# Kernel tuning notes

Measured on AMD Instinct MI355X. Metric: run time of the kernel, lower is better.

Reference implementation:

```python
import math
import jax
import jax.numpy as jnp
from jax import lax

D_MODEL = 2048
BATCH = 2
SEQ = 8192
DEPTH = 2
DEC_BATCH = 16
DEC_SEQ = 16
PAST_LEN = 2048

CHUNK = 64
QBLOCK = 128
N_A_LAYERS = DEPTH // 2
N_B_LAYERS = DEPTH - N_A_LAYERS
GDN_HEAD_K = 128
GDN_HEAD_V = 128
GDN_K_HEADS = D_MODEL // 128
GDN_V_HEADS = 2 * GDN_K_HEADS
GDN_QK_W = GDN_K_HEADS * GDN_HEAD_K
GDN_V_W = GDN_V_HEADS * GDN_HEAD_V
GDN_QKV_W = 2 * GDN_QK_W + GDN_V_W
GDN_IN_W = GDN_QKV_W + GDN_V_W + 2 * GDN_V_HEADS
GDN_CONV = 4
DIFF_HEAD_DIM = 128
DIFF_HEADS = D_MODEL // 256
DIFF_QK_W = 2 * DIFF_HEADS * DIFF_HEAD_DIM
DIFF_V_W = DIFF_HEADS * 2 * DIFF_HEAD_DIM
DIFF_SUBLN_EPS = 1e-5
NUM_BUCKETS = 32
MAX_DISTANCE = 128
D_FF = 11 * D_MODEL // 4
FFN_CONV = 3
NORM_EPS = 1e-6
NEG_INF = -1e30


def _rmsnorm(x, g, eps=NORM_EPS):
    xf = x.astype(jnp.float32)
    y = xf * lax.rsqrt(jnp.mean(xf * xf, axis=-1, keepdims=True) + eps)
    return (y * g.astype(jnp.float32)).astype(x.dtype)


def _l2norm(x):
    return x * lax.rsqrt(jnp.sum(x * x, axis=-1, keepdims=True) + 1e-6)


def _causal_dwconv(x, w, buf):
    L = x.shape[1]
    width = w.shape[0]
    xp = jnp.concatenate([buf.astype(x.dtype), x], axis=1)
    y = xp[:, 0:L] * w[0]
    for i in range(1, width):
        y = y + xp[:, i:i + L] * w[i]
    return y, xp[:, xp.shape[1] - (width - 1):]


def _gated_delta_rule(q, k, v, g, beta, S0):
    B, L, H, DK = q.shape
    DV = v.shape[-1]
    c = min(CHUNK, L)
    n = L // c

    def blk(t):
        return jnp.moveaxis(t.reshape((B, n, c, H) + t.shape[3:]), 3, 2)

    q, k, v, g, beta = blk(q), blk(k), blk(v), blk(g), blk(beta)
    G = jnp.cumsum(g, axis=-1)
    idx = jnp.arange(c)
    incl = idx[:, None] >= idx[None, :]
    strict = idx[:, None] > idx[None, :]
    dec_incl = jnp.exp(jnp.where(incl, G[..., :, None] - G[..., None, :], -jnp.inf))
    dec_strict = jnp.where(strict, dec_incl, 0.0)
    A = beta[..., :, None] * jnp.einsum('bnhid,bnhjd->bnhij', k, k) * dec_strict
    eye = jnp.eye(c, dtype=jnp.float32)
    rhs = jnp.concatenate([beta[..., None] * v, (beta * jnp.exp(G))[..., None] * k], axis=-1)
    sol = lax.linalg.triangular_solve(A + eye, rhs, left_side=True, lower=True, unit_diagonal=True)
    u_v, w = sol[..., :DV], sol[..., DV:]
    P = jnp.einsum('bnhid,bnhjd->bnhij', q, k) * dec_incl
    q_g = q * jnp.exp(G)[..., None]
    k_d = k * jnp.exp(G[..., -1:] - G)[..., None]
    g_last = jnp.exp(G[..., -1])

    def step(S, xs):
        u_v_c, w_c, P_c, q_g_c, k_d_c, g_last_c = xs
        u = u_v_c - jnp.einsum('bhck,bhkv->bhcv', w_c, S)
        o = jnp.einsum('bhck,bhkv->bhcv', q_g_c, S) + jnp.einsum('bhij,bhjv->bhiv', P_c, u)
        S = g_last_c[..., None, None] * S + jnp.einsum('bhck,bhcv->bhkv', k_d_c, u)
        return S, o

    xs = tuple(jnp.moveaxis(t, 1, 0) for t in (u_v, w, P, q_g, k_d, g_last))
    S, o = lax.scan(step, S0, xs)
    o = jnp.transpose(o, (1, 0, 3, 2, 4)).reshape(B, L, H, DV)
    return o, S


def _gdn_mixer(xn, S0, conv_buf, w_in, w_conv, a_log, dt_bias, out_norm, w_out):
    B, L, _ = xn.shape
    proj = xn @ w_in
    o0 = GDN_QKV_W
    o1 = o0 + GDN_V_W
    o2 = o1 + GDN_V_HEADS
    qkv, z, b, a = proj[..., :o0], proj[..., o0:o1], proj[..., o1:o2], proj[..., o2:]
    qkv, new_buf = _causal_dwconv(qkv, w_conv, conv_buf)
    qkv = jax.nn.silu(qkv).astype(jnp.float32)
    rep = GDN_V_HEADS // GDN_K_HEADS
    q = _l2norm(qkv[..., :GDN_QK_W].reshape(B, L, GDN_K_HEADS, GDN_HEAD_K)) * (GDN_HEAD_K ** -0.5)
    k = _l2norm(qkv[..., GDN_QK_W:2 * GDN_QK_W].reshape(B, L, GDN_K_HEADS, GDN_HEAD_K))
    q = jnp.repeat(q, rep, axis=2)
    k = jnp.repeat(k, rep, axis=2)
    v = qkv[..., 2 * GDN_QK_W:].reshape(B, L, GDN_V_HEADS, GDN_HEAD_V)
    beta = jax.nn.sigmoid(b.astype(jnp.float32))
    g = -jnp.exp(a_log.astype(jnp.float32)) * jax.nn.softplus(a.astype(jnp.float32) + dt_bias.astype(jnp.float32))
    o, S = _gated_delta_rule(q, k, v, g, beta, S0.astype(jnp.float32))
    o = _rmsnorm(o, out_norm) * jax.nn.silu(z.astype(jnp.float32)).reshape(B, L, GDN_V_HEADS, GDN_HEAD_V)
    y = o.reshape(B, L, GDN_V_W).astype(xn.dtype) @ w_out
    return y, S.astype(xn.dtype), new_buf


def _conv_ffn(xn, buf, w_up, w_conv, b_conv, w_down):
    u, new_buf = _causal_dwconv(xn @ w_up, w_conv, buf)
    u = u + b_conv
    gate, val = u[..., :D_FF], u[..., D_FF:]
    return (jax.nn.silu(gate) * val) @ w_down, new_buf


def _t5_bucket(rel):
    half = NUM_BUCKETS // 2
    exact = half // 2
    n = jnp.abs(rel)
    large = exact + (jnp.log(jnp.maximum(n, 1).astype(jnp.float32) / exact)
                     / math.log(MAX_DISTANCE / exact) * (half - exact)).astype(jnp.int32)
    large = jnp.minimum(large, half - 1)
    return jnp.where(rel > 0, half, 0) + jnp.where(n < exact, n, large)


def _diff_core(q, k, v, q_pos, k_pos, rel_bias, lam):
    logits = jnp.einsum('bqhmd,bkhmd->bhmqk', q, k, preferred_element_type=jnp.float32) * (DIFF_HEAD_DIM ** -0.5)
    bias = rel_bias[_t5_bucket(k_pos[None, :] - q_pos[:, None])].astype(jnp.float32)
    bias = jnp.transpose(bias, (2, 0, 1))[None, :, None]
    visible = (k_pos[None, :] // CHUNK) <= (q_pos[:, None] // CHUNK)
    p = jax.nn.softmax(jnp.where(visible, logits + bias, NEG_INF), axis=-1)
    wts = p[:, :, 0] - lam * p[:, :, 1]
    return jnp.einsum('bhqk,bkhe->bqhe', wts.astype(v.dtype), v)


def _attend_blocks(q, k, v, q_pos, k_pos, rel_bias, lam):
    B, L = q.shape[:2]
    nb = L // QBLOCK
    qb = jnp.swapaxes(q.reshape((B, nb, QBLOCK) + q.shape[2:]), 0, 1)
    pb = q_pos.reshape(nb, QBLOCK)
    ob = lax.map(lambda t: _diff_core(t[0], k, v, t[1], k_pos, rel_bias, lam), (qb, pb))
    return jnp.swapaxes(ob, 0, 1).reshape((B, L) + ob.shape[3:])


def _diff_mixer(xn, k_all, v_all, q_pos, k_pos, w_q, lq1, lk1, lq2, lk2, sub_norm, w_o, rel_bias, lam_init, sweep):
    B, L, _ = xn.shape
    q = (xn @ w_q).reshape(B, L, DIFF_HEADS, 2, DIFF_HEAD_DIM)
    k = k_all.reshape(B, k_all.shape[1], DIFF_HEADS, 2, DIFF_HEAD_DIM)
    f32 = jnp.float32
    lam = (jnp.exp(jnp.sum(lq1.astype(f32) * lk1.astype(f32)))
           - jnp.exp(jnp.sum(lq2.astype(f32) * lk2.astype(f32))) + lam_init)
    if sweep:
        o = _attend_blocks(q, k, v_all, q_pos, k_pos, rel_bias, lam)
    else:
        o = _diff_core(q, k, v_all, q_pos, k_pos, rel_bias, lam)
    o = _rmsnorm(o, sub_norm, eps=DIFF_SUBLN_EPS) * (1.0 - lam_init)
    return o.reshape(B, L, DIFF_V_W) @ w_o


def _trunk(x, pos0, st_gdn, st_gdn_conv, st_ffn_conv, cache_k, cache_v, p):
    B, L, _ = x.shape
    fresh = cache_k is None
    q_pos = pos0 + jnp.arange(L, dtype=jnp.int32)
    new_S, new_gconv, new_fconv = [], [], []
    k_sh = None
    v_sh = None
    h = x
    for layer in range(DEPTH):
        if layer < N_A_LAYERS:
            i = layer
            S0 = jnp.zeros((B, GDN_V_HEADS, GDN_HEAD_K, GDN_HEAD_V), x.dtype) if fresh else st_gdn[i]
            cb = jnp.zeros((B, GDN_CONV - 1, GDN_QKV_W), x.dtype) if fresh else st_gdn_conv[i]
            o, S, cb_new = _gdn_mixer(_rmsnorm(h, p['a_norm'][i]), S0, cb, p['a_w_in'][i], p['a_w_conv'][i],
                                      p['a_log'][i], p['a_dt_bias'][i], p['a_out_norm'][i], p['a_w_out'][i])
            h = h + o
            new_S.append(S)
            new_gconv.append(cb_new)
        else:
            j = layer - N_A_LAYERS
            lam_init = 0.8 - 0.6 * math.exp(-0.3 * layer)
            if fresh:
                k_all, v_all, k_pos = k_sh, v_sh, q_pos
            else:
                k_all = jnp.concatenate([cache_k, k_sh], axis=1)
                v_all = jnp.concatenate([cache_v, v_sh], axis=1)
                k_pos = jnp.arange(cache_k.shape[1] + L, dtype=jnp.int32)
            o = _diff_mixer(_rmsnorm(h, p['b_norm'][j]), k_all, v_all, q_pos, k_pos, p['b_w_q'][j],
                            p['b_lam_q1'][j], p['b_lam_k1'][j], p['b_lam_q2'][j], p['b_lam_k2'][j],
                            p['b_sub_norm'][j], p['b_w_o'][j], p['rel_bias'], lam_init, fresh)
            h = h + o
        fb = jnp.zeros((B, FFN_CONV - 1, 2 * D_FF), x.dtype) if fresh else st_ffn_conv[layer]
        o, fb_new = _conv_ffn(_rmsnorm(h, p['f_norm'][layer]), fb, p['f_w_up'][layer], p['f_w_conv'][layer],
                              p['f_b_conv'][layer], p['f_w_down'][layer])
        h = h + o
        new_fconv.append(fb_new)
        if layer == N_A_LAYERS - 1:
            kv = _rmsnorm(h, p['kv_norm']) @ p['w_kv']
            k_sh = kv[..., :DIFF_QK_W].reshape(B, L, 2 * DIFF_HEADS, DIFF_HEAD_DIM)
            v_sh = kv[..., DIFF_QK_W:].reshape(B, L, DIFF_HEADS, 2 * DIFF_HEAD_DIM)
    y = _rmsnorm(h, p['final_norm'])
    return y, jnp.stack(new_S), jnp.stack(new_gconv), jnp.stack(new_fconv), k_sh, v_sh


def setup_inputs(seed: int = 0) -> dict:
    key = jax.random.key(seed)
    ks = iter(list(jax.random.split(key, 48)))
    f32 = jnp.float32

    def nrm(shape, scale):
        return scale * jax.random.normal(next(ks), shape, f32)

    def gain(shape):
        return 1.0 + 0.01 * jax.random.normal(next(ks), shape, f32)

    dt = jnp.exp(jax.random.uniform(next(ks), (N_A_LAYERS, GDN_V_HEADS), f32,
                                    minval=math.log(1e-3), maxval=math.log(0.1)))
    return {
        'x_prompt': nrm((BATCH, SEQ, D_MODEL), 1.0),
        'x_sample': nrm((DEC_BATCH, DEC_SEQ, D_MODEL), 1.0),
        'state_gdn': nrm((N_A_LAYERS, DEC_BATCH, GDN_V_HEADS, GDN_HEAD_K, GDN_HEAD_V), 0.1),
        'state_gdn_conv': nrm((N_A_LAYERS, DEC_BATCH, GDN_CONV - 1, GDN_QKV_W), 1.0),
        'state_ffn_conv': nrm((DEPTH, DEC_BATCH, FFN_CONV - 1, 2 * D_FF), 1.0),
        'cache_k': nrm((DEC_BATCH, PAST_LEN, 2 * DIFF_HEADS, DIFF_HEAD_DIM), 1.0),
        'cache_v': nrm((DEC_BATCH, PAST_LEN, DIFF_HEADS, 2 * DIFF_HEAD_DIM), 1.0),
# ... rest of the reference not shown
```

## Files before the change

### kernel.hip

```cpp
#include <hip/hip_runtime.h>
#include <cstdio>
#include <cstdint>

constexpr int DM = 2048;
constexpr int SEQ = 8192, NB = 2, MP = NB * SEQ;
constexpr int DECB = 16, DECS = 16, MS = DECB * DECS;
constexpr int PAST = 2048;
constexpr int M = MP + MS;
constexpr int QKVW = 8192, VW = 4096, INW = 12352, INWP = 12544;
constexpr int DFF = 5632, UPW = 11264;
constexpr int NITEM_P = NB * 128 * 32, NITEM = NITEM_P + DECB * 32;
constexpr size_t O_Y = 0, O_PGDN = 34078720, O_PGC = 35127296, O_PFC = 35176448, O_PK = 35266560, O_PV = 68820992,
                 O_SGDN = 102375424, O_SGC = 110764032, O_SFC = 111157248, O_SK = 111878144, O_SV = 112402432, O_END = 112926720;
namespace pg8 {
#define PG8_LAS __attribute__((address_space(3)))
typedef unsigned short bf16_t;
typedef short bf16x8 __attribute__((ext_vector_type(8)));
typedef float f32x4 __attribute__((ext_vector_type(4)));
typedef unsigned u32x4 __attribute__((ext_vector_type(4)));
constexpr int BM = 256, BK = 64, HALF = 128, HTB = HALF * BK * 2  , STAGE_BYTES = 8 * HTB, NXCD = 8, WGM = 8;

__host__ __device__ __forceinline__ int lds_byte(int r, int c) { const int st = (r >> 4) * 2 + (c >> 5), rr = r & 15, cc = c & 31, ob = rr * 64 + cc * 2; return st * 1024 + (ob ^ (((ob >> 9) & 1) << 5)); }
__host__ __device__ __forceinline__ void stage_rc(int b, int& R, int& C) { const int st = b / 1024, sb = b % 1024, swz = sb ^ (((sb >> 9) & 1) << 5); R = (st >> 1) * 16 + swz / 64; C = (st & 1) * 32 + (swz % 64) / 2; }
__host__ __device__ __forceinline__ int perm32(int rho) { const int n = rho >> 4, i = rho & 15; return 8 * (i >> 2) + 4 * n + (i & 3); }
// ... 251 lines not shown
static_assert(WS_ACT + (size_t)M * DFF * 2 <= WS_END && WS_ATT + (size_t)M * DM * 2 <= WS_END, "region B");
static_assert((size_t)M * VW * 2 <= (O_SGDN - O_PK) * 4, "ON scratch");
constexpr int CW_BAR = 4096;

constexpr int LDS_BYTES = 159744;
constexpr int LDSCTL_OFF = 158720;
constexpr int NWAVES = 8;

#define GAS __attribute__((address_space(1)))
#define LAS __attribute__((address_space(3)))
#define DI __device__ __forceinline__
typedef unsigned short bf16;
typedef unsigned v4u __attribute__((ext_vector_type(4)));
typedef unsigned v2u __attribute__((ext_vector_type(2)));
typedef float f32x4 __attribute__((ext_vector_type(4)));
typedef float f32x16 __attribute__((ext_vector_type(16)));
typedef short bf16x8 __attribute__((ext_vector_type(8)));
typedef short bf16x4 __attribute__((ext_vector_type(4)));
#define LDS_WAIT() asm volatile("s_waitcnt lgkmcnt(0)" ::: "memory")
#define VM_WAIT() asm volatile("s_waitcnt vmcnt(0)" ::: "memory")
#define MFMA32(a, b, c) __builtin_amdgcn_mfma_f32_32x32x16_bf16((a), (b), (c), 0, 0, 0)
DI unsigned pk2(float lo, float hi) { return pg8::cvt_pk_bf16(lo, hi); }
DI float bf2f(unsigned short b) { return __builtin_bit_cast(float, ((unsigned)b) << 16); }
DI float bflo(unsigned w) { return __builtin_bit_cast(float, w << 16); }
DI float bfhi(unsigned w) { return __builtin_bit_cast(float, w & 0xffff0000u); }
DI void unpack8(const v4u w, float (&f)[8]) { f[0] = bflo(w.x); f[1] = bfhi(w.x); f[2] = bflo(w.y); f[3] = bfhi(w.y); f[4] = bflo(w.z); f[5] = bfhi(w.z); f[6] = bflo(w.w); f[7] = bfhi(w.w); }
DI v4u pack8(const float (&f)[8]) { v4u w; w.x = pk2(f[0], f[1]); w.y = pk2(f[2], f[3]); w.z = pk2(f[4], f[5]); w.w = pk2(f[6], f[7]); return w; }
DI int crow(int r, int hi) { return (r & 3) + 8 * (r >> 2) + 4 * hi; }
DI float wave_sum(float v) {
#pragma unroll
    for (int o = 1; o < 64; o <<= 1) v += __shfl_xor(v, o);
    return v;
}
DI float siluf(float x) { return x / (1.0f + __expf(-x)); }

#define XB_TMO      128
#define XB_XCNT(j)  (256  + 64 * (j))
#define XB_XSUB(j)  (1280 + 64 * (j))
#define XB_XGEN(j)  (2304 + 64 * (j))
#define XB_TOP      3328
#define XB_TOPGEN   3392
#define XCD_BAR_WORDS 3456
#define XB_SPIN_CAP (1u << 18)

__device__ __forceinline__ unsigned xb_ld(unsigned* p)              { return __hip_atomic_load(p, __ATOMIC_RELAXED, __HIP_MEMORY_SCOPE_AGENT); }
__device__ __forceinline__ unsigned xb_add(unsigned* p, unsigned v) { return __hip_atomic_fetch_add(p, v, __ATOMIC_RELAXED, __HIP_MEMORY_SCOPE_AGENT); }
__device__ __forceinline__ unsigned xb_xcc_id() { return (unsigned)__builtin_amdgcn_s_getreg((3 << 11) | 20) & 0xFu; }
#define XB_SPIN(cond, bar) do { unsigned _sp = 0; while (cond) { __builtin_amdgcn_s_sleep(1); \
    if ((++_sp & 255u) == 0u) { if (xb_ld(&(bar)[XB_TMO])) break; if (_sp > XB_SPIN_CAP) { atomicAdd(&(bar)[XB_TMO], 1u); break; } } } } while (0)

struct XcdBarrier {
    unsigned* bar; unsigned x;
    volatile LAS unsigned* st;
};

__device__ __forceinline__ XcdBarrier xcd_barrier_post(unsigned* bar, volatile LAS unsigned* st) {
    XcdBarrier b; b.bar = bar; b.x = xb_xcc_id(); b.st = st;
    if (threadIdx.x == 0) (void)xb_add(&bar[XB_XCNT(b.x)], 1u);
    return b;
}
__device__ __forceinline__ void xcd_barrier_complete(unsigned* bar, unsigned x, unsigned& nloc, unsigned& nx) {
    const unsigned G = gridDim.x * gridDim.y * gridDim.z;
    unsigned sum, cnt, mine, sp = 0u;
    for (;;) {
        sum = 0u; cnt = 0u; mine = 0u;
#pragma unroll
        for (unsigned j = 0; j < 16; ++j) { const unsigned c = xb_ld(&bar[XB_XCNT(j)]); sum += c; cnt += (c > 0u) ? 1u : 0u; mine = (j == x) ? c : mine; }
        if (sum == G) break;
// ... 187 lines not shown
#pragma unroll
            for (int s = 0; s < 8; ++s) { t00 = MFMA32(qf[0][s], kf[0][s], t00); t10 = MFMA32(qf[1][s], kf[0][s], t10); t11 = MFMA32(qf[1][s], kf[1][s], t11); }
            bf16* pp = PP + (size_t)it * 4096;
#pragma unroll
            for (int i = 0; i < 16; ++i) {
                const int r0 = crow(i, hh), r1 = 32 + r0;
                const float G0 = __shfl(G, r0), G1 = __shfl(G, r1);
                const float Gc0 = __shfl(G, c), Gc1 = __shfl(G, 32 + c);
                const float v00 = (r0 >= c) ? t00[i] * __expf(G0 - Gc0) : 0.f;
                const float v10 = t10[i] * __expf(G1 - Gc0);
                const float v11 = (r0 >= c) ? t11[i] * __expf(G1 - Gc1) : 0.f;
                pp[r0 * 64 + c] = (bf16)(pk2(v00, 0.f) & 0xffffu); pp[r0 * 64 + 32 + c] = 0;
                pp[r1 * 64 + c] = (bf16)(pk2(v10, 0.f) & 0xffffu); pp[r1 * 64 + 32 + c] = (bf16)(pk2(v11, 0.f) & 0xffffu);
            }
        }
        LDS_WAIT(); asm volatile("" ::: "memory");
        float T[64];
#pragma unroll
        for (int i = 0; i < 64; ++i) {
            float a = (lane == i) ? 1.0f : 0.f;
#pragma unroll
            for (int j = 0; j < i; ++j) a -= Al[i * 64 + j] * T[j];
            T[i] = a;
            asm volatile("" ::: "memory");
        }
        bf16* tp = TP + (size_t)it * 4096;
#pragma unroll
        for (int i = 0; i < 64; ++i) tp[i * 64 + lane] = (bf16)(pk2(T[i] * bt, 0.f) & 0xffffu);
        EG[(size_t)it * 64 + lane] = __expf(G); DL[(size_t)it * 64 + lane] = __expf(Glast - G);
        if (lane == 0) GL[it] = __expf(Glast);
        LDS_WAIT(); asm volatile("" ::: "memory");
    }
}
constexpr int SC_K = 0, SC_KDT = 17408, SC_Q = 35840, SC_RT = 53248, SC_TP = 71680, SC_P = 80896, SC_ST = 90112, SC_UT = 124928, SC_EG = 143360, SC_DL = 143616, SC_OS = SC_Q;
constexpr int LDK = 272, LDT = 144;
DI f32x16 mma_rows(f32x16 acc, const LAS unsigned char* arow, const LAS unsigned char* brow, int ksteps) {
    for (int s = 0; s < ksteps; ++s) acc = MFMA32(*(const LAS bf16x8*)(arow + 32 * s), *(const LAS bf16x8*)(brow + 32 * s), acc);
    return acc;
}
DI void scan_chain(Frame& F, const bool samp, const int b, const int h) {
    const int tid = F.tid, w = F.wave, lane = F.lane, c = lane & 31, hh = lane >> 5;
    LAS unsigned char* lds = F.lds;
    const bf16* QN = (const bf16*)(F.ws + WS_QN); const bf16* KN = (const bf16*)(F.ws + WS_KN); const bf16* VV = (const bf16*)(F.ws + WS_VV);
    const bf16* TP = (const bf16*)(F.ws + WS_TP); const bf16* PP = (const bf16*)(F.ws + WS_PP); const bf16* Z = (const bf16*)(F.ws + WS_Z);
    const float* EG = (const float*)(F.ws + WS_EG); const float* DL = (const float*)(F.ws + WS_DL); const float* GL = (const float*)(F.ws + WS_GL);
    bf16* ON = (bf16*)(F.out + O_PK);
    const int nsteps = samp ? 1 : 128, nv = samp ? 16 : 64, kh = h >> 1;
    const int dvt = w & 3, dk0 = (w >> 2) * 2;
    const int tt = w & 1, dt = w >> 1;
    f32x16 S[2];
#pragma unroll
    for (int q = 0; q < 2; ++q)
#pragma unroll
        for (int i = 0; i < 16; ++i) S[q][i] = samp ? F.in[I_SGDN][((size_t)(b * 32 + h) * 128 + 32 * (dk0 + q) + crow(i, hh)) * 128 + 32 * dvt + c] : 0.f;
    __syncthreads();
#define WRITE_ST() do { _Pragma("unroll") for (int q = 0; q < 2; ++q) _Pragma("unroll") for (int g4 = 0; g4 < 4; ++g4) { v2u pw; pw.x = pk2(S[q][4 * g4], S[q][4 * g4 + 1]); pw.y = pk2(S[q][4 * g4 + 2], S[q][4 * g4 + 3]); \
        *(LAS v2u*)(lds + SC_ST + (32 * dvt + c) * LDK + (32 * (dk0 + q) + 8 * g4 + 4 * hh) * 2) = pw; } } while (0)
    WRITE_ST();
    for (int n = 0; n < nsteps; ++n) {
        const int item = samp ? NITEM_P + b * 32 + h : (b * 128 + n) * 32 + h;
        const size_t m0 = samp ? (size_t)MP + b * 16 : (size_t)b * SEQ + (size_t)n * 64;
#pragma unroll
        for (int p2 = 0; p2 < 2; ++p2) { const int p = tid + 512 * p2, row = p >> 4, cc = p & 15;
            v4u kv = {0u, 0u, 0u, 0u}, qv = {0u, 0u, 0u, 0u}; float dl = 0.f;
            if (row < nv) { kv = *(const v4u*)(KN + (m0 + row) * DM + kh * 128 + cc * 8); qv = *(const v4u*)(QN + (m0 + row) * DM + kh * 128 + cc * 8); dl = DL[(size_t)item * 64 + row]; }
            *(LAS v4u*)(lds + SC_K + row * LDK + cc * 16) = kv; *(LAS v4u*)(lds + SC_Q + row * LDK + cc * 16) = qv;
            float kf[8]; unpack8(kv, kf);
#pragma unroll
            for (int e = 0; e < 8; ++e) *(LAS bf16*)(lds + SC_KDT + (cc * 8 + e) * LDT + row * 2) = (bf16)(pk2(kf[e] * dl, 0.f) & 0xffffu); }
        { const int row = tid >> 3, cc = tid & 7;
          *(LAS v4u*)(lds + SC_TP + row * LDT + cc * 16) = *(const v4u*)(TP + (size_t)item * 4096 + row * 64 + cc * 8);
          *(LAS v4u*)(lds + SC_P + row * LDT + cc * 16) = *(const v4u*)(PP + (size_t)item * 4096 + row * 64 + cc * 8); }
        if (tid < 64) *(LAS float*)(lds + SC_EG + tid * 4) = EG[(size_t)item * 64 + tid];
        const float gl = GL[item];
        __syncthreads();
        f32x16 ks = {}, qs = {};
        ks = mma_rows(ks, lds + SC_K + (32 * tt + c) * LDK + 16 * hh, lds + SC_ST + (32 * dt + c) * LDK + 16 * hh, 8);
        qs = mma_rows(qs, lds + SC_Q + (32 * tt + c) * LDK + 16 * hh, lds + SC_ST + (32 * dt + c) * LDK + 16 * hh, 8);
        float eg[16];
#pragma unroll
        for (int i = 0; i < 16; ++i) eg[i] = *(const LAS float*)(lds + SC_EG + (32 * tt + crow(i, hh)) * 4);
#pragma unroll
        for (int g4 = 0; g4 < 4; ++g4) { float r[4];
#pragma unroll
            for (int j = 0; j < 4; ++j) { const int i = 4 * g4 + j, tok = 32 * tt + crow(i, hh);
                const float vv = (tok < nv) ? bf2f(VV[(m0 + tok) * VW + h * 128 + 32 * dt + c]) : 0.f; r[j] = vv - eg[i] * ks[i]; }
            v2u pw; pw.x = pk2(r[0], r[1]); pw.y = pk2(r[2], r[3]);
            *(LAS v2u*)(lds + SC_RT + (32 * dt + c) * LDT + (32 * tt + 8 * g4 + 4 * hh) * 2) = pw; }
        __syncthreads();
        f32x16 u = {};
        u = mma_rows(u, lds + SC_TP + (32 * tt + c) * LDT + 16 * hh, lds + SC_RT + (32 * dt + c) * LDT + 16 * hh, 4);
#pragma unroll
        for (int g4 = 0; g4 < 4; ++g4) { v2u pw; pw.x = pk2(u[4 * g4], u[4 * g4 + 1]); pw.y = pk2(u[4 * g4 + 2], u[4 * g4 + 3]);
            *(LAS v2u*)(lds + SC_UT + (32 * dt + c) * LDT + (32 * tt + 8 * g4 + 4 * hh) * 2) = pw; }
        __syncthreads();
        f32x16 pu = {};
        pu = mma_rows(pu, lds + SC_P + (32 * tt + c) * LDT + 16 * hh, lds + SC_UT + (32 * dt + c) * LDT + 16 * hh, 4);
#pragma unroll
        for (int i = 0; i < 16; ++i) *(LAS float*)(lds + SC_OS + ((32 * tt + crow(i, hh)) * 132 + 32 * dt + c) * 4) = eg[i] * qs[i] + pu[i];
#pragma unroll
        for (int q = 0; q < 2; ++q) {
#pragma unroll
            for (int i = 0; i < 16; ++i) S[q][i] *= gl;
            S[q] = mma_rows(S[q], lds + SC_KDT + (32 * (dk0 + q) + c) * LDT + 16 * hh, lds + SC_UT + (32 * dvt + c) * LDT + 16 * hh, 4);
        }
        WRITE_ST();
        __syncthreads();
        { const int tok = tid >> 3, j8 = tid & 7; float ov[16]; float ss = 0.f;
#pragma unroll
          for (int e4 = 0; e4 < 4; ++e4) { const f32x4 x = *(const LAS f32x4*)(lds + SC_OS + (tok * 132 + j8 * 16 + e4 * 4) * 4); ov[4 * e4] = x[0]; ov[4 * e4 + 1] = x[1]; ov[4 * e4 + 2] = x[2]; ov[4 * e4 + 3] = x[3];
              ss += (x[0] * x[0] + x[1] * x[1]) + (x[2] * x[2] + x[3] * x[3]); }
          ss += __shfl_xor(ss, 1); ss += __shfl_xor(ss, 2); ss += __shfl_xor(ss, 4);
          const float rstd = rsqrtf(ss * (1.0f / 128.0f) + 1e-6f);
          if (tok < nv) { const size_t zo = (m0 + tok) * VW + h * 128 + j8 * 16; float zf[16];
              unpack8(*(const v4u*)(Z + zo), *(float(*)[8])&zf[0]); unpack8(*(const v4u*)(Z + zo + 8), *(float(*)[8])&zf[8]);
              float res[16];
#pragma unroll
              for (int e = 0; e < 16; ++e) res[e] = ov[e] * rstd * F.in[I_AONORM][j8 * 16 + e] * siluf(zf[e]);
              *(v4u*)(ON + zo) = pack8(*(float(*)[8])&res[0]); *(v4u*)(ON + zo + 8) = pack8(*(float(*)[8])&res[8]); } }
        __syncthreads();
    }
    float* so = F.out + (samp ? O_SGDN : O_PGDN) + (size_t)(b * 32 + h) * 16384;
#pragma unroll
    for (int q = 0; q < 2; ++q)
#pragma unroll
        for (int i = 0; i < 16; ++i) so[(32 * (dk0 + q) + crow(i, hh)) * 128 + 32 * dvt + c] = S[q][i];
#undef WRITE_ST
}
DI void p_scan(Frame& F) {
    const int nW = F.G, bx = blockIdx.x;
    for (int ch = bx; ch < NB * 32; ch += nW) scan_chain(F, false, ch >> 5, ch & 31);
    int start, stride;
    if (nW > NB * 32) { start = bx - NB * 32; stride = nW - NB * 32; } else { start = bx; stride = nW; }
    if (start >= 0) for (int ch = start; ch < DECB * 32; ch += stride) scan_chain(F, true, ch >> 5, ch & 31);
}
DI void p_ffnconv(Frame& F, const int layer) {
    const int gw = F.vcu * NWAVES + F.wave, NGW = F.G * NWAVES, lane = F.lane;
    const bf16* UP = (const bf16*)(F.ws + WS_UP); bf16* ACT = (bf16*)(F.ws + WS_ACT);
    const float* wconv = F.in[I_FWCONV] + (size_t)layer * 3 * UPW; const float* bconv = F.in[I_FBCONV] + (size_t)layer * UPW;
    constexpr int NTB = MP / 16 + DECB, NCC = DFF / 512;
    for (int it = gw; it < NTB * NCC; it += NGW) {
        const int tb = it / NCC, cc = it - tb * NCC, c0 = cc * 512 + lane * 8;
        const bool samp = tb >= MP / 16; const int b = samp ? tb - MP / 16 : tb >> 9; const int t0 = samp ? 0 : (tb & 511) * 16;
        const size_t mbase = samp ? (size_t)MP + b * 16 : (size_t)b * SEQ; const int L = samp ? DECS : SEQ;
        float wg[3][8], wv[3][8], bg[8], bv[8];
#pragma unroll
        for (int i = 0; i < 3; ++i)
#pragma unroll
            for (int e = 0; e < 8; ++e) { wg[i][e] = wconv[i * UPW + c0 + e]; wv[i][e] = wconv[i * UPW + DFF + c0 + e]; }
#pragma unroll
        for (int e = 0; e < 8; ++e) { bg[e] = bconv[c0 + e]; bv[e] = bconv[DFF + c0 + e]; }
        float hg[2][8], hv[2][8];
#pragma unroll
        for (int j = 0; j < 2; ++j) { const int t = t0 - 2 + j;
            if (t >= 0) { unpack8(*(const v4u*)(UP + (mbase + t) * UPW + c0), hg[j]); unpack8(*(const v4u*)(UP + (mbase + t) * UPW + DFF + c0), hv[j]); }
            else if (samp) { const float* sp = F.in[I_SFC] + ((size_t)(layer * DECB + b) * 2 + (t + 2)) * UPW + c0;
#pragma unroll
                for (int e = 0; e < 8; ++e) { hg[j][e] = sp[e]; hv[j][e] = sp[DFF + e]; } }
            else {
#pragma unroll
// ... 16 lines not shown
        }
    }
}
DI void p_final(Frame& F) {
    const int gw = F.vcu * NWAVES + F.wave, NGW = F.G * NWAVES, lane = F.lane;
    const float* ssq = (const float*)(F.ws + WS_SSQ + 4 * SSQ_STRIDE); const float* gain = F.in[I_FINAL];
    for (int m = gw; m < M; m += NGW) {
        float s = (lane < 32) ? ssq[(size_t)m * 32 + lane] : 0.f; s = wave_sum(s);
        const float rstd = rsqrtf(s * (1.0f / 2048.0f) + 1e-6f);
        f32x4* y4 = (f32x4*)(F.out + (size_t)m * DM) + lane; const f32x4* g4 = (const f32x4*)gain + lane;
#pragma unroll
        for (int j = 0; j < 8; ++j) { const f32x4 v = y4[64 * j]; y4[64 * j] = v * rstd * g4[64 * j]; }
    }
}
DI void p_cacheconv(Frame& F, const float* src, bf16* dst) {
    const size_t nthr = (size_t)F.G * 512, t0 = (size_t)F.vcu * 512 + F.tid;
    constexpr size_t NP = (size_t)DECB * PAST * DM / 8;
    for (size_t p = t0; p < NP; p += nthr) {
        const size_t row = p >> 8, c8 = p & 255, b = row >> 11, key = row & 2047;
        const f32x4 a = *(const f32x4*)(src + p * 8), bq = *(const f32x4*)(src + p * 8 + 4);
        v4u o; o.x = pk2(a[0], a[1]); o.y = pk2(a[2], a[3]); o.z = pk2(bq[0], bq[1]); o.w = pk2(bq[2], bq[3]);
        *(v4u*)(dst + (b * (PAST + DECS) + key) * DM + c8 * 8) = o;
    }
}
constexpr int AT_K = 0, AT_V = 65536, AT_W = 131072, AT_BT = 147456, AT_X = 149504;
constexpr float ATT_C = 0.08838834764831845f * 1.4426950408889634f;
constexpr float LAM_INIT = 0.35550906759718507f;
constexpr int CW_ATTQ = 64;
struct AttnUnit { const bf16* Kp; const bf16* Vp; int h, nq, qpos0, nkeys; size_t mq0; };
DI int t5_bucket(int rel) { const int n = rel < 0 ? -rel : rel; int v; if (n < 8) v = n; else { v = 2 + (31 - __builtin_clz((unsigned)(n * n))); v = v > 15 ? 15 : v; } return (rel > 0 ? 16 : 0) + v; }
#define KSWZ(row, colB) ((row) * 256 + ((colB) ^ (((row) & 7) << 4)))
DI int v_st(int k, int c) { return ((k >> 3) * 8 + (c >> 5)) * 512 + ((k & 7) * 32 + (c & 31)) * 2; }
DI int v_rd_base(int lane) { return ((lane & 3) << 3) | (((lane >> 2) & 3) << 6) | (((lane >> 4) & 1) << 5) | (((lane >> 5) & 1) << 8); }
template <int OFF> DI bf16x4 tr_read(int vb) { bf16x4 r; asm volatile("ds_read_b64_tr_b16 %0, %1 offset:%2" : "=&v"(r) : "v"(vb), "i"(OFF) : "memory"); return r; }
struct AtStage { v4u k[4]; v4u v[4]; };
DI void at_load(AtStage& S, const AttnUnit& U, const int kt, const bool withV, int tid) {
    asm volatile("" : "+v"(tid));
#pragma unroll
    for (int i = 0; i < 4; ++i) { const int key = 32 * (i & 1) + (tid >> 4); int kg = kt * 64 + key; kg = kg < U.nkeys ? kg : U.nkeys - 1;
        S.k[i] = *(const v4u*)(U.Kp + (size_t)kg * DM + (2 * U.h + (i >> 1)) * 128 + (tid & 15) * 8); }
    if (withV) {
#pragma unroll
        for (int i = 0; i < 4; ++i) { const int g = (tid >> 6) + 8 * i, key = (g >> 2) * 8 + (tid & 7), cc = (g & 3) * 8 + ((tid >> 3) & 7); int kg = kt * 64 + key; kg = kg < U.nkeys ? kg : U.nkeys - 1;
            S.v[i] = *(const v4u*)(U.Vp + (size_t)kg * DM + U.h * 256 + cc * 8); }
    }
}
DI void at_store(const AtStage& S, LAS unsigned char* lds, const int buf, const bool withV, int tid) {
    asm volatile("" : "+v"(tid));
#pragma unroll
    for (int i = 0; i < 4; ++i) { const int key = 32 * (i & 1) + (tid >> 4);
        *(LAS v4u*)(lds + AT_K + buf * 32768 + (i >> 1) * 16384 + KSWZ(key, (tid & 15) * 16)) = S.k[i]; }
    if (withV) {
#pragma unroll
        for (int i = 0; i < 4; ++i) { const int g = (tid >> 6) + 8 * i, key = (g >> 2) * 8 + (tid & 7), cc = (g & 3) * 8 + ((tid >> 3) & 7);
            *(LAS v4u*)(lds + AT_V + buf * 32768 + v_st(key, cc * 8)) = S.v[i]; }
    }
}
template <int NBATCH> DI void at_scores2(LAS unsigned char* lds, const AttnUnit& U, const bf16x8 (&qf)[2][8], const int kbase, const int kt, const int pi, const int qpos_lane, const int mode, f32x16& t1, f32x16& t2, const int c, const int hh) {
    f32x16 a1 = {}, a2 = {};
#pragma unroll
    for (int s0 = 0; s0 < 8; s0 += NBATCH) {
        bf16x8 k0[NBATCH], k1[NBATCH];
#pragma unroll
        for (int s = 0; s < NBATCH; ++s) { k0[s] = *(const LAS bf16x8*)(lds + kbase + KSWZ(32 * pi + c, 32 * (s0 + s) + 16 * hh)); k1[s] = *(const LAS bf16x8*)(lds + kbase + 16384 + KSWZ(32 * pi + c, 32 * (s0 + s) + 16 * hh)); }
        __builtin_amdgcn_sched_barrier(0);
#pragma unroll
        for (int s = 0; s < NBATCH; ++s) { a1 = MFMA32(k0[s], qf[0][s0 + s], a1); a2 = MFMA32(k1[s], qf[1][s0 + s], a2); }
// ... 262 lines not shown
```

Before: 8.101 ms.

## Warp-specialize GDN chunk scan with double-buffered loader waves and register-resident state

Restructures the delta-rule chunk scan so that four waves act as loaders. They prefetch the next chunk's K/Q/V/T/P tiles into a double-buffered LDS region and also run the gated RMSNorm of earlier chunks. The other four waves keep the full 128x128 state in registers and run the MFMA chain, reading transposed operands with ds_read_b64_tr_b16 instead of building a scaled K^T tile in LDS. The decay is folded into u rather than into K. This is meant to hide global-load latency and remove several LDS round trips and barriers per chunk, at the cost of higher register pressure and a more complex schedule. Also swaps the division in SiLU for a fast reciprocal.

```diff
diff --git a/kernel.hip b/kernel.hip
--- a/kernel.hip
+++ b/kernel.hip
@@ -307,8 +307,9 @@
     for (int o = 1; o < 64; o <<= 1) v += __shfl_xor(v, o);
     return v;
 }
-DI float siluf(float x) { return x / (1.0f + __expf(-x)); }
-
+DI float siluf(float x) { return x * __builtin_amdgcn_rcpf(1.0f + __expf(-x)); }
+
+template <int OFF> DI bf16x4 tr_read(int vb) { bf16x4 r; asm volatile("ds_read_b64_tr_b16 %0, %1 offset:%2" : "=&v"(r) : "v"(vb), "i"(OFF) : "memory"); return r; }
 #define XB_TMO      128
 #define XB_XCNT(j)  (256  + 64 * (j))
 #define XB_XSUB(j)  (1280 + 64 * (j))
@@ -562,100 +563,227 @@
         LDS_WAIT(); asm volatile("" ::: "memory");
     }
 }
-constexpr int SC_K = 0, SC_KDT = 17408, SC_Q = 35840, SC_RT = 53248, SC_TP = 71680, SC_P = 80896, SC_ST = 90112, SC_UT = 124928, SC_EG = 143360, SC_DL = 143616, SC_OS = SC_Q;
+constexpr int SB_K = 0, SB_Q = 17408, SB_V = 34816, SB_TP = 52224, SB_PP = 61440, SB_SIZE = 70656, SB_EG = 2 * SB_SIZE;
 constexpr int LDK = 272, LDT = 144;
-DI f32x16 mma_rows(f32x16 acc, const LAS unsigned char* arow, const LAS unsigned char* brow, int ksteps) {
-    for (int s = 0; s < ksteps; ++s) acc = MFMA32(*(const LAS bf16x8*)(arow + 32 * s), *(const LAS bf16x8*)(brow + 32 * s), acc);
-    return acc;
+DI bf16x8 frag_perm(const LAS unsigned char* p) {
+    const v2u lo = *(const LAS v2u*)p, hi = *(const LAS v2u*)(p + 16); const v4u x = {lo.x, lo.y, hi.x, hi.y}; return __builtin_bit_cast(bf16x8, x); }
+DI bf16x8 pack_acc(const f32x16& a, const int s2) {
+    v4u x; x.x = pk2(a[8 * s2], a[8 * s2 + 1]); x.y = pk2(a[8 * s2 + 2], a[8 * s2 + 3]); x.z = pk2(a[8 * s2 + 4], a[8 * s2 + 5]); x.w = pk2(a[8 * s2 + 6], a[8 * s2 + 7]); return __builtin_bit_cast(bf16x8, x); }
+struct ScanLd { v4u k[4], q[4], v[4], tp[2], pp[2]; float e0, e1; };
+DI void scan_issue(ScanLd& L, Frame& F, const int lt, const int item, const size_t m0, const int nv, const int h) {
+    const bf16* QN = (const bf16*)(F.ws + WS_QN); const bf16* KN = (const bf16*)(F.ws + WS_KN); const bf16* VV = (const bf16*)(F.ws + WS_VV);
+    const bf16* TP = (const bf16*)(F.ws + WS_TP); const bf16* PP = (const bf16*)(F.ws + WS_PP);
+    const float* EG = (const float*)(F.ws + WS_EG); const float* DL = (const float*)(F.ws + WS_DL); const float* GL = (const float*)(F.ws + WS_GL);
+    const int kh = h >> 1;
+#pragma unroll
+    for (int i = 0; i < 4; ++i) { const int p = lt + 256 * i, row = p >> 4, cc = p & 15; const v4u z4 = {0u, 0u, 0u, 0u};
+        L.k[i] = (row < nv) ? *(const v4u*)(KN + (m0 + row) * DM + kh * 128 + cc * 8) : z4;
+        L.q[i] = (row < nv) ? *(const v4u*)(QN + (m0 + row) * DM + kh * 128 + cc * 8) : z4;
+        L.v[i] = (row < nv) ? *(const v4u*)(VV + (m0 + row) * VW + h * 128 + cc * 8) : z4; }
+#pragma unroll
+    for (int i = 0; i < 2; ++i) { const int p = lt + 256 * i, row = p >> 3, cc = p & 7;
+        L.tp[i] = *(const v4u*)(TP + (size_t)item * 4096 + row * 64 + cc * 8); L.pp[i] = *(const v4u*)(PP + (size_t)item * 4096 + row * 64 + cc * 8); }
+    L.e0 = (lt < 64) ? EG[(size_t)item * 64 + lt] : ((lt < 128) ? DL[(size_t)item * 64 + lt - 64] : GL[item]);
+}
+DI void st_perm(LAS unsigned char* rowbase, const int cc, const v4u x) {
+    LAS unsigned char* g = rowbase + (cc >> 1) * 32 + (cc & 1) * 8;
+    *(LAS v2u*)g = (v2u){x.x, x.y}; *(LAS v2u*)(g + 16) = (v2u){x.z, x.w};
+}
+DI void scan_write(const ScanLd& L, LAS unsigned char* lds, const int buf, const int lt) {
+    LAS unsigned char* B = lds + buf * SB_SIZE;
+#pragma unroll
+    for (int i = 0; i < 4; ++i) { const int p = lt + 256 * i, row = p >> 4, cc = p & 15;
+        *(LAS v4u*)(B + SB_K + row * LDK + cc * 16) = L.k[i]; st_perm(B + SB_Q + row * LDK, cc, L.q[i]);
+        *(LAS v4u*)(B + SB_V + row * LDK + cc * 16) = L.v[i]; }
+#pragma unroll
+    for (int i = 0; i < 2; ++i) { const int p = lt + 256 * i, row = p >> 3, cc = p & 7;
+        st_perm(B + SB_TP + row * LDT, cc, L.tp[i]); st_perm(B + SB_PP + row * LDT, cc, L.pp[i]); }
+    if (lt <= 128) *(LAS float*)(lds + SB_EG + buf * 1024 + lt * 4) = L.e0;
+}
+struct ScanNm { v4u o[4], z[4]; };
+DI void scan_norm_load(ScanNm& N, Frame& F, const int lt, const size_t m0, const int nv, const int h) {
+    const bf16* ON = (const bf16*)(F.out + O_PK); const bf16* Z = (const bf16*)(F.ws + WS_Z);
+    const int tok = lt >> 2, qd = lt & 3; const size_t off = (m0 + (tok < nv ? tok : 0)) * VW + h * 128 + qd * 32;
+#pragma unroll
+    for (int i = 0; i < 4; ++i) { N.o[i] = *(const v4u*)(ON + off + 8 * i); N.z[i] = *(const v4u*)(Z + off + 8 * i); }
+}
+DI void scan_norm_finish(const ScanNm& N, Frame& F, const int lt, const size_t m0, const int nv, const int h) {
+    bf16* ON = (bf16*)(F.out + O_PK); const LAS float* gn = (const LAS float*)(F.lds + SB_EG + 2048);
+    const int tok = lt >> 2, qd = lt & 3; const size_t off = (m0 + tok) * VW + h * 128 + qd * 32;
+    float ss = 0.f;
+#pragma unroll
+    for (int i = 0; i < 4; ++i) { float o8[8]; unpack8(N.o[i], o8);
+#pragma unroll
+        for (int e = 0; e < 8; ++e) ss += o8[e] * o8[e]; }
+    ss += __shfl_xor(ss, 1); ss += __shfl_xor(ss, 2);
+    const float rstd = rsqrtf(ss * (1.0f / 128.0f) + 1e-6f);
+    if (tok < nv) {
+#pragma unroll
+        for (int i = 0; i < 4; ++i) { float o8[8], z8[8]; unpack8(N.o[i], o8); unpack8(N.z[i], z8);
+            const f32x4 g0 = *(const LAS f32x4*)(gn + qd * 32 + 8 * i), g1 = *(const LAS f32x4*)(gn + qd * 32 + 8 * i + 4);
+#pragma unroll
+            for (int e = 0; e < 8; ++e) o8[e] = o8[e] * rstd * (e < 4 ? g0[e & 3] : g1[e & 3]) * siluf(z8[e]);
+            *(v4u*)(ON + off + 8 * i) = pack8(o8); }
+    }
 }
 DI void scan_chain(Frame& F, const bool samp, const int b, const int h) {
-    const int tid = F.tid, w = F.wave, lane = F.lane, c = lane & 31, hh = lane >> 5;
+    const int tid = F.tid, w = F.wave;
     LAS unsigned char* lds = F.lds;
-    const bf16* QN = (const bf16*)(F.ws + WS_QN); const bf16* KN = (const bf16*)(F.ws + WS_KN); const bf16* VV = (const bf16*)(F.ws + WS_VV);
-    const bf16* TP = (const bf16*)(F.ws + WS_TP); const bf16* PP = (const bf16*)(F.ws + WS_PP); const bf16* Z = (const bf16*)(F.ws + WS_Z);
-    const float* EG = (const float*)(F.ws + WS_EG); const float* DL = (const float*)(F.ws + WS_DL); const float* GL = (const float*)(F.ws + WS_GL);
     bf16* ON = (bf16*)(F.out + O_PK);
-    const int nsteps = samp ? 1 : 128, nv = samp ? 16 : 64, kh = h >> 1;
-    const int dvt = w & 3, dk0 = (w >> 2) * 2;
-    const int tt = w & 1, dt = w >> 1;
-    f32x16 S[2];
-#pragma unroll
-    for (int q = 0; q < 2; ++q)
-#pragma unroll
-        for (int i = 0; i < 16; ++i) S[q][i] = samp ? F.in[I_SGDN][((size_t)(b * 32 + h) * 128 + 32 * (dk0 + q) + crow(i, hh)) * 128 + 32 * dvt + c] : 0.f;
+    const int nsteps = samp ? 1 : 128, nv = samp ? 16 : 64;
+    const bool loader = w >= 4; const int lt = tid - 256;
+#define SC_ITEM(n) (samp ? NITEM_P + b * 32 + h : (b * 128 + (n)) * 32 + h)
+#define SC_M0(n) (samp ? (size_t)MP + b * 16 : (size_t)b * SEQ + (size_t)(n) * 64)
+    f32x16 S[4];
     __syncthreads();
-#define WRITE_ST() do { _Pragma("unroll") for (int q = 0; q < 2; ++q) _Pragma("unroll") for (int g4 = 0; g4 < 4; ++g4) { v2u pw; pw.x = pk2(S[q][4 * g4], S[q][4 * g4 + 1]); pw.y = pk2(S[q][4 * g4 + 2], S[q][4 * g4 + 3]); \
-        *(LAS v2u*)(lds + SC_ST + (32 * dvt + c) * LDK + (32 * (dk0 + q) + 8 * g4 + 4 * hh) * 2) = pw; } } while (0)
-    WRITE_ST();
-    for (int n = 0; n < nsteps; ++n) {
-        const int item = samp ? NITEM_P + b * 32 + h : (b * 128 + n) * 32 + h;
-        const size_t m0 = samp ? (size_t)MP + b * 16 : (size_t)b * SEQ + (size_t)n * 64;
-#pragma unroll
-        for (int p2 = 0; p2 < 2; ++p2) { const int p = tid + 512 * p2, row = p >> 4, cc = p & 15;
-            v4u kv = {0u, 0u, 0u, 0u}, qv = {0u, 0u, 0u, 0u}; float dl = 0.f;
-            if (row < nv) { kv = *(const v4u*)(KN + (m0 + row) * DM + kh * 128 + cc * 8); qv = *(const v4u*)(QN + (m0 + row) * DM + kh * 128 + cc * 8); dl = DL[(size_t)item * 64 + row]; }
-            *(LAS v4u*)(lds + SC_K + row * LDK + cc * 16) = kv; *(LAS v4u*)(lds + SC_Q + row * LDK + cc * 16) = qv;
-            float kf[8]; unpack8(kv, kf);
-#pragma unroll
-            for (int e = 0; e < 8; ++e) *(LAS bf16*)(lds + SC_KDT + (cc * 8 + e) * LDT + row * 2) = (bf16)(pk2(kf[e] * dl, 0.f) & 0xffffu); }
-        { const int row = tid >> 3, cc = tid & 7;
-          *(LAS v4u*)(lds + SC_TP + row * LDT + cc * 16) = *(const v4u*)(TP + (size_t)item * 4096 + row * 64 + cc * 8);
-          *(LAS v4u*)(lds + SC_P + row * LDT + cc * 16) = *(const v4u*)(PP + (size_t)item * 4096 + row * 64 + cc * 8); }
-        if (tid < 64) *(LAS float*)(lds + SC_EG + tid * 4) = EG[(size_t)item * 64 + tid];
-        const float gl = GL[item];
+    if (tid < 128) *(LAS float*)(lds + SB_EG + 2048 + tid * 4) = F.in[I_AONORM][tid];
+    if (samp) {
+        const float* s0 = F.in[I_SGDN] + (size_t)(b * 32 + h) * 16384;
+#pragma unroll
+        for (int i = 0; i < 8; ++i) *(LAS f32x4*)(lds + (tid + 512 * i) * 16) = *(const f32x4*)(s0 + (tid + 512 * i) * 4);
         __syncthreads();
-        f32x16 ks = {}, qs = {};
-        ks = mma_rows(ks, lds + SC_K + (32 * tt + c) * LDK + 16 * hh, lds + SC_ST + (32 * dt + c) * LDK + 16 * hh, 8);
-        qs = mma_rows(qs, lds + SC_Q + (32 * tt + c) * LDK + 16 * hh, lds + SC_ST + (32 * dt + c) * LDK + 16 * hh, 8);
-        float eg[16];
-#pragma unroll
-        for (int i = 0; i < 16; ++i) eg[i] = *(const LAS float*)(lds + SC_EG + (32 * tt + crow(i, hh)) * 4);
-#pragma unroll
-        for (int g4 = 0; g4 < 4; ++g4) { float r[4];
-#pragma unroll
-            for (int j = 0; j < 4; ++j) { const int i = 4 * g4 + j, tok = 32 * tt + crow(i, hh);
-                const float vv = (tok < nv) ? bf2f(VV[(m0 + tok) * VW + h * 128 + 32 * dt + c]) : 0.f; r[j] = vv - eg[i] * ks[i]; }
-            v2u pw; pw.x = pk2(r[0], r[1]); pw.y = pk2(r[2], r[3]);
-            *(LAS v2u*)(lds + SC_RT + (32 * dt + c) * LDT + (32 * tt + 8 * g4 + 4 * hh) * 2) = pw; }
+        if (!loader) { const int lane = F.lane, c = lane & 31, hh = lane >> 5, dvb = 32 * w;
+#pragma unroll
+            for (int i4 = 0; i4 < 4; ++i4)
+#pragma unroll
+                for (int i = 0; i < 16; ++i) S[i4][i] = *(const LAS float*)(lds + ((32 * i4 + crow(i, hh)) * 128 + dvb + c) * 4); }
         __syncthreads();
-        f32x16 u = {};
-        u = mma_rows(u, lds + SC_TP + (32 * tt + c) * LDT + 16 * hh, lds + SC_RT + (32 * dt + c) * LDT + 16 * hh, 4);
-#pragma unroll
-        for (int g4 = 0; g4 < 4; ++g4) { v2u pw; pw.x = pk2(u[4 * g4], u[4 * g4 + 1]); pw.y = pk2(u[4 * g4 + 2], u[4 * g4 + 3]);
-            *(LAS v2u*)(lds + SC_UT + (32 * dt + c) * LDT + (32 * tt + 8 * g4 + 4 * hh) * 2) = pw; }
+    } else {
+#pragma unroll
+        for (int i4 = 0; i4 < 4; ++i4)
+#pragma unroll
+            for (int i = 0; i < 16; ++i) S[i4][i] = 0.f;
+    }
+    if (loader) {
+        ScanLd L; ScanNm N;
+        { int lv = lt; asm volatile("" : "+v"(lv)); scan_issue(L, F, lv, SC_ITEM(0), SC_M0(0), nv, h); scan_write(L, lds, 0, lv); if (nsteps > 1) scan_issue(L, F, lv, SC_ITEM(1), SC_M0(1), nv, h); }
         __syncthreads();
-        f32x16 pu = {};
-        pu = mma_rows(pu, lds + SC_P + (32 * tt + c) * LDT + 16 * hh, lds + SC_UT + (32 * dt + c) * LDT + 16 * hh, 4);
-#pragma unroll
-        for (int i = 0; i < 16; ++i) *(LAS float*)(lds + SC_OS + ((32 * tt + crow(i, hh)) * 132 + 32 * dt + c) * 4) = eg[i] * qs[i] + pu[i];
-#pragma unroll
-        for (int q = 0; q < 2; ++q) {
-#pragma unroll
-            for (int i = 0; i < 16; ++i) S[q][i] *= gl;
-            S[q] = mma_rows(S[q], lds + SC_KDT + (32 * (dk0 + q) + c) * LDT + 16 * hh, lds + SC_UT + (32 * dvt + c) * LDT + 16 * hh, 4);
-        }
-        WRITE_ST();
+        for (int n = 0; n < nsteps; ++n) {
+            int lv = lt; asm volatile("" : "+v"(lv));
+            if (n >= 3) scan_norm_finish(N, F, lv, SC_M0(n - 3), nv, h);
+            if (n + 1 < nsteps) scan_write(L, lds, (n + 1) & 1, lv);
+            if (n >= 2) scan_norm_load(N, F, lv, SC_M0(n - 2), nv, h);
+            if (n + 2 < nsteps) scan_issue(L, F, lv, SC_ITEM(n + 2), SC_M0(n + 2), nv, h);
+            __syncthreads();
+        }
         __syncthreads();
-        { const int tok = tid >> 3, j8 = tid & 7; float ov[16]; float ss = 0.f;
-#pragma unroll
-          for (int e4 = 0; e4 < 4; ++e4) { const f32x4 x = *(const LAS f32x4*)(lds + SC_OS + (tok * 132 + j8 * 16 + e4 * 4) * 4); ov[4 * e4] = x[0]; ov[4 * e4 + 1] = x[1]; ov[4 * e4 + 2] = x[2]; ov[4 * e4 + 3] = x[3];
-              ss += (x[0] * x[0] + x[1] * x[1]) + (x[2] * x[2] + x[3] * x[3]); }
-          ss += __shfl_xor(ss, 1); ss += __shfl_xor(ss, 2); ss += __shfl_xor(ss, 4);
-          const float rstd = rsqrtf(ss * (1.0f / 128.0f) + 1e-6f);
-          if (tok < nv) { const size_t zo = (m0 + tok) * VW + h * 128 + j8 * 16; float zf[16];
-              unpack8(*(const v4u*)(Z + zo), *(float(*)[8])&zf[0]); unpack8(*(const v4u*)(Z + zo + 8), *(float(*)[8])&zf[8]);
-              float res[16];
-#pragma unroll
-              for (int e = 0; e < 16; ++e) res[e] = ov[e] * rstd * F.in[I_AONORM][j8 * 16 + e] * siluf(zf[e]);
-              *(v4u*)(ON + zo) = pack8(*(float(*)[8])&res[0]); *(v4u*)(ON + zo + 8) = pack8(*(float(*)[8])&res[8]); } }
+        { int lv = lt; asm volatile("" : "+v"(lv));
+          if (nsteps >= 3) scan_norm_finish(N, F, lv, SC_M0(nsteps - 3), nv, h);
+          if (nsteps >= 2) { scan_norm_load(N, F, lv, SC_M0(nsteps - 2), nv, h); scan_norm_finish(N, F, lv, SC_M0(nsteps - 2), nv, h); }
+          scan_norm_load(N, F, lv, SC_M0(nsteps - 1), nv, h); scan_norm_finish(N, F, lv, SC_M0(nsteps - 1), nv, h); }
+    } else {
         __syncthreads();
-    }
-    float* so = F.out + (samp ? O_SGDN : O_PGDN) + (size_t)(b * 32 + h) * 16384;
-#pragma unroll
-    for (int q = 0; q < 2; ++q)
-#pragma unroll
-        for (int i = 0; i < 16; ++i) so[(32 * (dk0 + q) + crow(i, hh)) * 128 + 32 * dvt + c] = S[q][i];
-#undef WRITE_ST
+        for (int n = 0; n < nsteps; ++n) {
+            int lane = F.lane; asm volatile("" : "+v"(lane));
+            const int c = lane & 31, hh = lane >> 5, dvb = 32 * w;
+            const LAS unsigned char* B = lds + (n & 1) * SB_SIZE; const LAS float* egp = (const LAS float*)(lds + SB_EG + (n & 1) * 1024);
+            const size_t m0 = SC_M0(n);
+            bf16x8 Sb[8];
+#pragma unroll
+            for (int i4 = 0; i4 < 4; ++i4) { Sb[2 * i4] = pack_acc(S[i4], 0); Sb[2 * i4 + 1] = pack_acc(S[i4], 1); }
+            f32x16 ks[2] = {{}, {}}, qs[2] = {{}, {}};
+            const LAS unsigned char* pk0 = B + SB_K + c * LDK + 8 * hh; const LAS unsigned char* pq1 = B + SB_Q + c * LDK + 16 * hh;
+            bf16x8 fa[4], fb[4], tf[8];
+#define LDKQ(dst, s8) do { dst[0] = frag_perm(pk0 + 32 * (s8)); dst[1] = frag_perm(pk0 + 32 * LDK + 32 * (s8)); dst[2] = *(const LAS bf16x8*)(pq1 + 32 * (s8)); dst[3] = *(const LAS bf16x8*)(pq1 + 32 * LDK + 32 * (s8)); } while (0)
+#define MMKQ(src, s8) do { ks[0] = MFMA32(src[0], Sb[s8], ks[0]); ks[1] = MFMA32(src[1], Sb[s8], ks[1]); qs[0] = MFMA32(src[2], Sb[s8], qs[0]); qs[1] = MFMA32(src[3], Sb[s8], qs[1]); } while (0)
+#define SBAR() __builtin_amdgcn_sched_barrier(0)
+            LDKQ(fa, 0); SBAR();
+            LDKQ(fb, 1); SBAR(); MMKQ(fa, 0); SBAR();
+            LDKQ(fa, 2); SBAR(); MMKQ(fb, 1); SBAR();
+            LDKQ(fb, 3); SBAR(); MMKQ(fa, 2); SBAR();
+            LDKQ(fa, 4); SBAR(); MMKQ(fb, 3); SBAR();
+            LDKQ(fb, 5); SBAR(); MMKQ(fa, 4); SBAR();
+            LDKQ(fa, 6); SBAR(); MMKQ(fb, 5); SBAR();
+            LDKQ(fb, 7); SBAR(); MMKQ(fa, 6); SBAR();
+#pragma unroll
+            for (int s4 = 0; s4 < 4; ++s4) { tf[2 * s4] = *(const LAS bf16x8*)(B + SB_TP + c * LDT + 32 * s4 + 16 * hh); tf[2 * s4 + 1] = *(const LAS bf16x8*)(B + SB_TP + (32 + c) * LDT + 32 * s4 + 16 * hh); }
+            SBAR(); MMKQ(fb, 7); SBAR();
+#undef LDKQ
+#undef MMKQ
+            bf16x8 rf[4];
+            { const int vbv = (int)(unsigned)(size_t)(B + SB_V) + (4 * hh + ((lane >> 2) & 3)) * LDK + ((lane >> 4) & 1) * 32 + (lane & 3) * 8 + dvb * 2;
+              const bf16x4 v00 = tr_read<0 * LDK>(vbv), v01 = tr_read<8 * LDK>(vbv), v02 = tr_read<16 * LDK>(vbv), v03 = tr_read<24 * LDK>(vbv);
+              const bf16x4 v10 = tr_read<32 * LDK>(vbv), v11 = tr_read<40 * LDK>(vbv), v12 = tr_read<48 * LDK>(vbv), v13 = tr_read<56 * LDK>(vbv);
+              asm volatile("s_waitcnt lgkmcnt(0)" ::: "memory"); SBAR();
+#define RROW(tt, g4, V) do { const f32x4 e4 = *(const LAS f32x4*)(egp + 32 * (tt) + 8 * (g4) + 4 * hh); \
+                  r[4 * (g4)] = bf2f((bf16)V[0]) - e4[0] * ks[tt][4 * (g4)]; r[4 * (g4) + 1] = bf2f((bf16)V[1]) - e4[1] * ks[tt][4 * (g4) + 1]; \
+                  r[4 * (g4) + 2] = bf2f((bf16)V[2]) - e4[2] * ks[tt][4 * (g4) + 2]; r[4 * (g4) + 3] = bf2f((bf16)V[3]) - e4[3] * ks[tt][4 * (g4) + 3]; } while (0)
+              { f32x16 r; RROW(0, 0, v00); RROW(0, 1, v01); RROW(0, 2, v02); RROW(0, 3, v03); rf[0] = pack_acc(r, 0); rf[1] = pack_acc(r, 1); }
+              { f32x16 r; RROW(1, 0, v10); RROW(1, 1, v11); RROW(1, 2, v12); RROW(1, 3, v13); rf[2] = pack_acc(r, 0); rf[3] = pack_acc(r, 1); }
+#undef RROW
+            }
+            SBAR();
+            f32x16 u[2] = {{}, {}};
+#pragma unroll
+            for (int s4 = 0; s4 < 4; ++s4) { u[0] = MFMA32(tf[2 * s4], rf[s4], u[0]); u[1] = MFMA32(tf[2 * s4 + 1], rf[s4], u[1]); }
+            SBAR();
+            bf16x8 pf[8];
+#pragma unroll
+            for (int s4 = 0; s4 < 4; ++s4) { pf[2 * s4] = *(const LAS bf16x8*)(B + SB_PP + c * LDT + 32 * s4 + 16 * hh); pf[2 * s4 + 1] = *(const LAS bf16x8*)(B + SB_PP + (32 + c) * LDT + 32 * s4 + 16 * hh); }
+            const float gl = egp[128];
+            SBAR();
+            bf16x8 uf[4], upf[4];
+#pragma unroll
+            for (int tt = 0; tt < 2; ++tt) { uf[2 * tt] = pack_acc(u[tt], 0); uf[2 * tt + 1] = pack_acc(u[tt], 1); f32x16 up;
+#pragma unroll
+                for (int g4 = 0; g4 < 4; ++g4) { const f32x4 d4 = *(const LAS f32x4*)(egp + 64 + 32 * tt + 8 * g4 + 4 * hh);
+                    up[4 * g4] = u[tt][4 * g4] * d4[0]; up[4 * g4 + 1] = u[tt][4 * g4 + 1] * d4[1]; up[4 * g4 + 2] = u[tt][4 * g4 + 2] * d4[2]; up[4 * g4 + 3] = u[tt][4 * g4 + 3] * d4[3]; }
+                upf[2 * tt] = pack_acc(up, 0); upf[2 * tt + 1] = pack_acc(up, 1); }
+            f32x16 pu[2] = {{}, {}};
+#pragma unroll
+            for (int s4 = 0; s4 < 4; ++s4) { pu[0] = MFMA32(pf[2 * s4], uf[s4], pu[0]); pu[1] = MFMA32(pf[2 * s4 + 1], uf[s4], pu[1]); }
+            SBAR();
+            { const int vb = (int)(unsigned)(size_t)(B + SB_K) + (4 * hh + ((lane >> 2) & 3)) * LDK + ((lane >> 4) & 1) * 32 + (lane & 3) * 8;
+#pragma unroll
+              for (int i4 = 0; i4 < 4; ++i4) {
+#pragma unroll
+                  for (int i = 0; i < 16; ++i) S[i4][i] *= gl; }
+#define KTPK(L, H) (bf16x8){L[0], L[1], L[2], L[3], H[0], H[1], H[2], H[3]}
+#define KTLD(P, s4) const bf16x4 P##l0 = tr_read<16 * (s4) * LDK>(vb), P##h0 = tr_read<(16 * (s4) + 8) * LDK>(vb), P##l1 = tr_read<16 * (s4) * LDK + 64>(vb), P##h1 = tr_read<(16 * (s4) + 8) * LDK + 64>(vb), \
+                  P##l2 = tr_read<16 * (s4) * LDK + 128>(vb), P##h2 = tr_read<(16 * (s4) + 8) * LDK + 128>(vb), P##l3 = tr_read<16 * (s4) * LDK + 192>(vb), P##h3 = tr_read<(16 * (s4) + 8) * LDK + 192>(vb)
+#define KTMM(P, s4) do { S[0] = MFMA32(KTPK(P##l0, P##h0), upf[s4], S[0]); S[1] = MFMA32(KTPK(P##l1, P##h1), upf[s4], S[1]); S[2] = MFMA32(KTPK(P##l2, P##h2), upf[s4], S[2]); S[3] = MFMA32(KTPK(P##l3, P##h3), upf[s4], S[3]); } while (0)
+              KTLD(a, 0); KTLD(b, 1);
+              asm volatile("s_waitcnt lgkmcnt(0)" ::: "memory"); SBAR();
+              KTMM(a, 0); KTMM(b, 1); SBAR();
+              KTLD(d, 2); KTLD(e, 3);
+              asm volatile("s_waitcnt lgkmcnt(0)" ::: "memory"); SBAR();
+              KTMM(d, 2); KTMM(e, 3); SBAR();
+#undef KTLD
+#undef KTMM
+#undef KTPK
+            }
+#undef SBAR
+            { LAS unsigned char* ob = lds + (n & 1) * SB_SIZE + SB_V + dvb * 2;
+#pragma unroll
+              for (int ti = 0; ti < 2; ++ti)
+#pragma unroll
+                for (int g4 = 0; g4 < 4; ++g4) { const int tk = 32 * ti + 8 * g4 + 4 * hh; const f32x4 e4 = *(const LAS f32x4*)(egp + tk);
+#pragma unroll
+                    for (int j = 0; j < 4; ++j) *(LAS bf16*)(ob + (tk + j) * LDK + c * 2) = (bf16)(pk2(e4[j] * qs[ti][4 * g4 + j] + pu[ti][4 * g4 + j], 0.f) & 0xffffu); }
+              LDS_WAIT();
+#pragma unroll
+              for (int j = 0; j < 4; ++j) { const int p = lane + 64 * j, tok = p >> 2, part = p & 3;
+                const v4u x = *(const LAS v4u*)(ob + tok * LDK + part * 16);
+                if (tok < nv) *(v4u*)(ON + (m0 + tok) * VW + h * 128 + dvb + part * 8) = x; } }
+            asm volatile("s_waitcnt vmcnt(4)" ::: "memory");
+            __syncthreads();
+        }
+        asm volatile("s_waitcnt vmcnt(0)" ::: "memory");
+        __syncthreads();
+        {
+            const int lane = F.lane, c = lane & 31, hh = lane >> 5, dvb = 32 * w;
+#pragma unroll
+            for (int i4 = 0; i4 < 4; ++i4)
+#pragma unroll
+                for (int i = 0; i < 16; ++i) *(LAS float*)(lds + ((32 * i4 + crow(i, hh)) * 128 + dvb + c) * 4) = S[i4][i];
+        }
+    }
+    __syncthreads();
+    { float* so = F.out + (samp ? O_SGDN : O_PGDN) + (size_t)(b * 32 + h) * 16384;
+#pragma unroll
+      for (int i = 0; i < 8; ++i) *(f32x4*)(so + (tid + 512 * i) * 4) = *(const LAS f32x4*)(lds + (tid + 512 * i) * 16); }
+#undef SC_ITEM
+#undef SC_M0
 }
 DI void p_scan(Frame& F) {
     const int nW = F.G, bx = blockIdx.x;
@@ -738,7 +866,6 @@
 #define KSWZ(row, colB) ((row) * 256 + ((colB) ^ (((row) & 7) << 4)))
 DI int v_st(int k, int c) { return ((k >> 3) * 8 + (c >> 5)) * 512 + ((k & 7) * 32 + (c & 31)) * 2; }
 DI int v_rd_base(int lane) { return ((lane & 3) << 3) | (((lane >> 2) & 3) << 6) | (((lane >> 4) & 1) << 5) | (((lane >> 5) & 1) << 8); }
-template <int OFF> DI bf16x4 tr_read(int vb) { bf16x4 r; asm volatile("ds_read_b64_tr_b16 %0, %1 offset:%2" : "=&v"(r) : "v"(vb), "i"(OFF) : "memory"); return r; }
 struct AtStage { v4u k[4]; v4u v[4]; };
 DI void at_load(AtStage& S, const AttnUnit& U, const int kt, const bool withV, int tid) {
     asm volatile("" : "+v"(tid));
```

Measured after the change: 7.752 ms. 1.05x faster.
